# Kernel optimization log

Measured on AMD Instinct MI355X. Metric: run time of the kernel, lower is better.

Reference implementation:

```python
"""Hybrid bidirectional encoder trunk: DEPTH post-norm (DeepNorm) layers.

Each layer:  x <- LN(a*x + 0.5*SwiGLU_1(x))                     (macaron half-step FFN)
             x <- LN(a*x + W_out [A | B | C | D](x W_in))          (parallel head groups)
             x <- LN(a*x + 0.5*SwiGLU_2(x))                     (macaron half-step FFN)
with a = (2*DEPTH)^(1/4).  Head groups (4 heads x 64 = 256 output channels each):
  A: windowed GQA (|t-s| <= 128, banded 128-blocks), learned per-head sink logit, ALiBi
  B: multi-head latent attention (low-rank q / kv, decoupled rotary key), dense bidirectional
  C: GQA with per-head RMS-normalised q/k and 2-D axial rotary over the (t//64, t%64) grid
  D: differential attention (softmax1 - lambda*softmax2) with ALiBi and per-head RMSNorm
Input x: (BATCH, SEQ, D_MODEL) float32.  Output: (BATCH, SEQ, D_MODEL).
"""
import math
import jax, jax.numpy as jnp
from jax import lax

D_MODEL = 1024
BATCH = 2
SEQ = 16384
DEPTH = 4

HEAD_DIM = 64
BLK = 128
GRID_W = 64
WIN_HEADS = 4
WIN_KV_HEADS = 2
WINDOW = 128
MLA_HEADS = 4
MLA_Q_RANK = 256
MLA_KV_RANK = 128
MLA_NOPE = 64
MLA_ROPE = 32
MLA_V = 64
AX_HEADS = 4
AX_KV_HEADS = 2
DIFF_HEADS = 4
DIFF_QK = 32
DIFF_V = 64
A_COLS = (WIN_HEADS + 2 * WIN_KV_HEADS) * HEAD_DIM
B_COLS = MLA_Q_RANK + MLA_KV_RANK + MLA_ROPE
C_COLS = (AX_HEADS + 2 * AX_KV_HEADS) * HEAD_DIM
D_COLS = DIFF_HEADS * (4 * DIFF_QK + DIFF_V)
N_IN = A_COLS + B_COLS + C_COLS + D_COLS
D_MIX = WIN_HEADS * HEAD_DIM + MLA_HEADS * MLA_V + AX_HEADS * HEAD_DIM + DIFF_HEADS * DIFF_V
D_FF = 2816
ROPE_BASE = 10000.0
NORM_EPS = 1e-5
NEG_INF = -1e30


def _layer_norm(x, g, b):
    xf = x.astype(jnp.float32)
    mu = jnp.mean(xf, -1, keepdims=True)
    xc = xf - mu
    var = jnp.mean(xc * xc, -1, keepdims=True)
    y = xc * lax.rsqrt(var + NORM_EPS) * g.astype(jnp.float32) + b.astype(jnp.float32)
    return y.astype(x.dtype)


def _rms_norm(x, g):
    xf = x.astype(jnp.float32)
    y = xf * lax.rsqrt(jnp.mean(xf * xf, -1, keepdims=True) + NORM_EPS)
    return (y * g.astype(jnp.float32)).astype(x.dtype)


def _swiglu(h, w_gu, w_down):
    gate, up = jnp.split(h @ w_gu, 2, axis=-1)
    return (jax.nn.silu(gate) * up) @ w_down


def _alibi_slopes(n):
    return 2.0 ** (-8.0 * (jnp.arange(n, dtype=jnp.float32) + 1.0) / n)


def _rope_angles(pos, dim):
    inv = ROPE_BASE ** (-jnp.arange(0, dim, 2, dtype=jnp.float32) / dim)
    ang = pos.astype(jnp.float32)[:, None] * inv[None, :]
    return jnp.cos(ang), jnp.sin(ang)


def _apply_rope(x, cos, sin):
    c = cos[:, None, :]
    s = sin[:, None, :]
    x1, x2 = jnp.split(x.astype(jnp.float32), 2, axis=-1)
    return jnp.concatenate([x1 * c - x2 * s, x1 * s + x2 * c], -1).astype(x.dtype)


def _dense_attention(q, k, v, scale):
    B, S, Hq, Dk = q.shape
    Hkv = k.shape[2]
    G = Hq // Hkv
    nb = S // BLK
    qb = q.reshape(B, nb, BLK, Hkv, G, Dk).transpose(1, 0, 2, 3, 4, 5)

    def block(qi):
        s = jnp.einsum('bqhgd,bkhd->bhgqk', qi, k).astype(jnp.float32) * scale
        p = jax.nn.softmax(s, axis=-1)
        return jnp.einsum('bhgqk,bkhd->bqhgd', p.astype(v.dtype), v)

    o = lax.map(block, qb)
    return o.transpose(1, 0, 2, 3, 4, 5).reshape(B, S, Hq * v.shape[-1])


def _mixer_window(a, sink, slopes):
    B, S, _ = a.shape
    nb = S // BLK
    G = WIN_HEADS // WIN_KV_HEADS
    q, k, v = jnp.split(a, [WIN_HEADS * HEAD_DIM, (WIN_HEADS + WIN_KV_HEADS) * HEAD_DIM], axis=-1)
    qb = q.reshape(B, nb, BLK, WIN_KV_HEADS, G, HEAD_DIM)

    def band(t):
        tp = jnp.pad(t.reshape(B, S, WIN_KV_HEADS, HEAD_DIM), ((0, 0), (BLK, BLK), (0, 0), (0, 0)))
        tp = tp.reshape(B, nb + 2, BLK, WIN_KV_HEADS, HEAD_DIM)
        return jnp.concatenate([tp[:, :-2], tp[:, 1:-1], tp[:, 2:]], axis=2)

    kw = band(k)
    vw = band(v)
    s = jnp.einsum('bnqhgd,bnkhd->bnhgqk', qb, kw).astype(jnp.float32) * (HEAD_DIM ** -0.5)
    dist = jnp.abs(jnp.arange(BLK)[:, None] - jnp.arange(3 * BLK)[None, :] + BLK)
    kpos = jnp.arange(nb)[:, None] * BLK - BLK + jnp.arange(3 * BLK)[None, :]
    allowed = (dist <= WINDOW)[None] & ((kpos >= 0) & (kpos < S))[:, None, :]
    bias = -slopes.reshape(WIN_KV_HEADS, G, 1, 1) * dist.astype(jnp.float32)
    s = jnp.where(allowed[None, :, None, None], s + bias, NEG_INF)
    sink_logit = jnp.broadcast_to(sink.astype(jnp.float32).reshape(1, 1, WIN_KV_HEADS, G, 1, 1),
                                  s.shape[:-1] + (1,))
    p = jax.nn.softmax(jnp.concatenate([s, sink_logit], axis=-1), axis=-1)[..., :-1]
    o = jnp.einsum('bnhgqk,bnkhd->bnqhgd', p.astype(vw.dtype), vw)
    return o.reshape(B, S, WIN_HEADS * HEAD_DIM)


def _mixer_mla(b, q_norm_g, w_uq, kv_norm_g, w_ukv, pos):
    B, S, _ = b.shape
    c_q, c_kv, k_rope = jnp.split(b, [MLA_Q_RANK, MLA_Q_RANK + MLA_KV_RANK], axis=-1)
    q = (_rms_norm(c_q, q_norm_g) @ w_uq).reshape(B, S, MLA_HEADS, MLA_NOPE + MLA_ROPE)
    kv = (_rms_norm(c_kv, kv_norm_g) @ w_ukv).reshape(B, S, MLA_HEADS, MLA_NOPE + MLA_V)
    cos, sin = _rope_angles(pos, MLA_ROPE)
    q = jnp.concatenate([q[..., :MLA_NOPE], _apply_rope(q[..., MLA_NOPE:], cos, sin)], axis=-1)
    k_r = _apply_rope(k_rope[:, :, None, :], cos, sin)
    k = jnp.concatenate([kv[..., :MLA_NOPE], jnp.broadcast_to(k_r, (B, S, MLA_HEADS, MLA_ROPE))], axis=-1)
    v = kv[..., MLA_NOPE:]
    return _dense_attention(q, k, v, (MLA_NOPE + MLA_ROPE) ** -0.5)


def _mixer_axial(c, q_g, k_g):
    B, S, _ = c.shape
    q, k, v = jnp.split(c, [AX_HEADS * HEAD_DIM, (AX_HEADS + AX_KV_HEADS) * HEAD_DIM], axis=-1)
    q = _rms_norm(q.reshape(B, S, AX_HEADS, HEAD_DIM), q_g)
    k = _rms_norm(k.reshape(B, S, AX_KV_HEADS, HEAD_DIM), k_g)
    v = v.reshape(B, S, AX_KV_HEADS, HEAD_DIM)
    rows = S // GRID_W
    row = jnp.repeat(jnp.arange(rows, dtype=jnp.int32), GRID_W)
    col = jnp.tile(jnp.arange(GRID_W, dtype=jnp.int32), rows)
    half = HEAD_DIM // 2
    cr, sr = _rope_angles(row, half)
    cc, sc = _rope_angles(col, half)

    def axial(t):
        return jnp.concatenate([_apply_rope(t[..., :half], cr, sr), _apply_rope(t[..., half:], cc, sc)], axis=-1)

    return _dense_attention(axial(q), axial(k), v, HEAD_DIM ** -0.5)


def _mixer_diff(d, lam_params, subln_g, slopes, layer_idx):
    B, S, _ = d.shape
    H = DIFF_HEADS
    q, k, v = jnp.split(d, [H * 2 * DIFF_QK, H * 4 * DIFF_QK], axis=-1)
    q = q.reshape(B, S, H, 2, DIFF_QK)
    k = k.reshape(B, S, H, 2, DIFF_QK)
    v = v.reshape(B, S, H, DIFF_V)
    lam_init = 0.8 - 0.6 * math.exp(-0.3 * layer_idx)
    lp = lam_params.astype(jnp.float32)
    lam = jnp.exp(jnp.sum(lp[0] * lp[1])) - jnp.exp(jnp.sum(lp[2] * lp[3])) + lam_init
    nb = S // BLK
    qb = q.reshape(B, nb, BLK, H, 2, DIFF_QK).transpose(1, 0, 2, 3, 4, 5)
    kpos = jnp.arange(S)
    scale = DIFF_QK ** -0.5

    def block(args):
        qi, i = args
        tq = i * BLK + jnp.arange(BLK)
        dist = jnp.abs(tq[:, None] - kpos[None, :]).astype(jnp.float32)
        bias = -slopes[:, None, None] * dist
        s = jnp.einsum('bqhmd,bkhmd->bhmqk', qi, k).astype(jnp.float32) * scale + bias[None, :, None]
        p = jax.nn.softmax(s, axis=-1)
        w = p[:, :, 0] - lam * p[:, :, 1]
        return jnp.einsum('bhqk,bkhd->bqhd', w.astype(v.dtype), v)

    o = lax.map(block, (qb, jnp.arange(nb)))
    o = o.transpose(1, 0, 2, 3, 4).reshape(B, S, H, DIFF_V)
    o = _rms_norm(o, subln_g) * (1.0 - lam_init)
    return o.reshape(B, S, H * DIFF_V)


def _token_mixers(h, w_in, sink, mla_q_norm, mla_w_uq, mla_kv_norm, mla_w_ukv,
                  ax_q_norm, ax_k_norm, diff_lambda, diff_subln, w_out, layer_idx):
    S = h.shape[1]
    proj = h @ w_in
    a, b, c, d = jnp.split(proj, [A_COLS, A_COLS + B_COLS, A_COLS + B_COLS + C_COLS], axis=-1)
    pos = jnp.arange(S, dtype=jnp.int32)
    slopes = _alibi_slopes(WIN_HEADS + DIFF_HEADS)
    o_a = _mixer_window(a, sink, slopes[:WIN_HEADS])
    o_b = _mixer_mla(b, mla_q_norm, mla_w_uq, mla_kv_norm, mla_w_ukv, pos)
    o_c = _mixer_axial(c, ax_q_norm, ax_k_norm)
    o_d = _mixer_diff(d, diff_lambda, diff_subln, slopes[WIN_HEADS:], layer_idx)
    return jnp.concatenate([o_a, o_b, o_c, o_d], axis=-1) @ w_out


def setup_inputs(seed: int = 0) -> dict:
    key = jax.random.key(seed)
    ks = jax.random.split(key, 20)
    f32 = jnp.float32
    beta = (8 * DEPTH) ** -0.25

    def nrm(k, shape, scale):
        return jax.random.normal(k, shape, f32) * scale

    return {
        "x": nrm(ks[0], (BATCH, SEQ, D_MODEL), 1.0),
        "w_in": nrm(ks[1], (DEPTH, D_MODEL, N_IN), D_MODEL ** -0.5),
        "win_sink": nrm(ks[2], (DEPTH, WIN_HEADS), 0.5),
        "mla_q_norm": 1.0 + nrm(ks[3], (DEPTH, MLA_Q_RANK), 0.02),
        "mla_w_uq": nrm(ks[4], (DEPTH, MLA_Q_RANK, MLA_HEADS * (MLA_NOPE + MLA_ROPE)), MLA_Q_RANK ** -0.5),
        "mla_kv_norm": 1.0 + nrm(ks[5], (DEPTH, MLA_KV_RANK), 0.02),
        "mla_w_ukv": nrm(ks[6], (DEPTH, MLA_KV_RANK, MLA_HEADS * (MLA_NOPE + MLA_V)), MLA_KV_RANK ** -0.5),
        "ax_q_norm": 1.0 + nrm(ks[7], (DEPTH, HEAD_DIM), 0.02),
        "ax_k_norm": 1.0 + nrm(ks[8], (DEPTH, HEAD_DIM), 0.02),
        "diff_lambda": nrm(ks[9], (DEPTH, 4, DIFF_QK), 0.1),
        "diff_subln": 1.0 + nrm(ks[10], (DEPTH, DIFF_V), 0.02),
        "w_out": nrm(ks[11], (DEPTH, D_MIX, D_MODEL), beta * D_MIX ** -0.5),
        "ffn_w_gu": nrm(ks[12], (DEPTH, 2, D_MODEL, 2 * D_FF), D_MODEL ** -0.5),
        "ffn_w_down": nrm(ks[13], (DEPTH, 2, D_FF, D_MODEL), beta * D_FF ** -0.5),
        "ln_g": 1.0 + nrm(ks[14], (DEPTH, 3, D_MODEL), 0.02),
        "ln_b": nrm(ks[15], (DEPTH, 3, D_MODEL), 0.02),
    }


def reference(x, w_in, win_sink, mla_q_norm, mla_w_uq, mla_kv_norm, mla_w_ukv,
              ax_q_norm, ax_k_norm, diff_lambda, diff_subln, w_out,
              ffn_w_gu, ffn_w_down, ln_g, ln_b):
    alpha = (2 * DEPTH) ** 0.25
    for l in range(DEPTH):
        x = _layer_norm(alpha * x + 0.5 * _swiglu(x, ffn_w_gu[l, 0], ffn_w_down[l, 0]), ln_g[l, 0], ln_b[l, 0])
        mix = _token_mixers(x, w_in[l], win_sink[l], mla_q_norm[l], mla_w_uq[l], mla_kv_norm[l], mla_w_ukv[l],
                            ax_q_norm[l], ax_k_norm[l], diff_lambda[l], diff_subln[l], w_out[l], l)
        x = _layer_norm(alpha * x + mix, ln_g[l, 1], ln_b[l, 1])
        x = _layer_norm(alpha * x + 0.5 * _swiglu(x, ffn_w_gu[l, 1], ffn_w_down[l, 1]), ln_g[l, 2], ln_b[l, 2])
    return x
```

## Files before the change

kernel.hip:

```cpp
#include <hip/hip_runtime.h>
#include <hip/hip_cooperative_groups.h>
#include <cstdio>
#include <cstdint>
#include <cmath>
namespace cg = cooperative_groups;
namespace pg8 {
#define PG8_LAS __attribute__((address_space(3)))
typedef unsigned short bf16_t;
typedef short bf16x8 __attribute__((ext_vector_type(8)));
typedef float f32x4 __attribute__((ext_vector_type(4)));
typedef unsigned u32x4 __attribute__((ext_vector_type(4)));
constexpr int BM = 256, BK = 64, HALF = 128, HTB = HALF * BK * 2  , STAGE_BYTES = 8 * HTB, NXCD = 8, WGM = 8;

__host__ __device__ __forceinline__ int lds_byte(int r, int c) { const int st = (r >> 4) * 2 + (c >> 5), rr = r & 15, cc = c & 31, ob = rr * 64 + cc * 2; return st * 1024 + (ob ^ (((ob >> 9) & 1) << 5)); }
__host__ __device__ __forceinline__ void stage_rc(int b, int& R, int& C) { const int st = b / 1024, sb = b % 1024, swz = sb ^ (((sb >> 9) & 1) << 5); R = (st >> 1) * 16 + swz / 64; C = (st & 1) * 32 + (swz % 64) / 2; }
__host__ __device__ __forceinline__ int perm32(int rho) { const int n = rho >> 4, i = rho & 15; return 8 * (i >> 2) + 4 * n + (i & 3); }

struct Unit { int pm, pn; };
struct Gemm { const bf16_t* A; const bf16_t* Bt; int M, N, K; };

struct StaticOrder {
    int nM, nN, nwg, G, c;
    __host__ __device__ void init(int M, int N, int G_, int c_) { nM = M / BM; nN = N / BM; nwg = nM * nN; G = G_; c = c_; }
    __host__ __device__ bool next(int i, Unit& u) const {
// ... 444 lines not shown
    }
}

__device__ __forceinline__ void sincos_rev(float ang, float& s, float& c) {
    double d = (double)ang * 0.15915494309189535; d -= __builtin_rint(d); const float f = (float)d;
    s = __builtin_amdgcn_sinf(f); c = __builtin_amdgcn_cosf(f);
}
__device__ __forceinline__ void rope8(float (&v)[8], bool first, float pos, int i0, KP p) {
#pragma unroll
    for (int e = 0; e < 8; ++e) {
        const float other = __shfl_xor(v[e], 2);
        const float inv = i0 ? p->inv32[8 + e] : p->inv32[e];
        float s, c; sincos_rev(pos * inv, s, c);
        v[e] = first ? (v[e] * c - other * s) : (other * s + v[e] * c);
    }
}
__device__ __forceinline__ void prep_phase(KP p, int l, int vcu, int G) {
    const int tid = tid_fresh(), lane = tid & 63, wave = __builtin_amdgcn_readfirstlane(tid >> 6);
    const int gw = vcu * NWAVES + wave, NGW = G * NWAVES;
    bf16_t* proj = (bf16_t*)(p->ws + WS_PROJ); bf16_t* qb = (bf16_t*)(p->ws + WS_QB); bf16_t* kb = (bf16_t*)(p->ws + WS_KB); bf16_t* vb = (bf16_t*)(p->ws + WS_VB);
    float cg[8];
    { const float* gsrc = (lane < 32 ? p->ax_q_norm : p->ax_k_norm) + l * 64 + 8 * (lane & 7);
#pragma unroll
      for (int e = 0; e < 8; ++e) cg[e] = gsrc[e]; }
    float km0 = 0.f, km1 = 0.f;
    float kb0 = 0.f, kb1 = 0.f, kc0 = 0.f, kc1 = 0.f;
    for (int tok = gw; tok < T; tok += NGW) {
        const int t = tok & (SEQ - 1);
        bf16_t* pr = proj + (size_t)tok * NPROJ;
        const int l48 = lane < 48 ? lane : 0, l32 = lane < 32 ? lane : 0, l4 = lane < 4 ? lane : 0;
        const u32x4 in_cq = *(const u32x4*)(pr + PCQ + 8 * l48), in_qup = *(const u32x4*)(pr + PQUP + 8 * l48), in_kv = *(const u32x4*)(pr + PKVUP + 8 * lane);
        const u32x4 in_kr = *(const u32x4*)(pr + PKR + 8 * l4), in_c = *(const u32x4*)(pr + PC + 8 * l48), in_dk = *(const u32x4*)(pr + PD + 256 + 8 * l32);
        { float s = 0.f;
          if (lane < 32) { float v[8]; unpack8(in_dk, v);
#pragma unroll
              for (int e = 0; e < 8; ++e) s += v[e] * v[e]; }
          s += __shfl_xor(s, 1); s += __shfl_xor(s, 2);
          if (tok < SEQ) km0 = fmaxf(km0, s); else km1 = fmaxf(km1, s); }
        float ssq = 0.f;
        if (lane < 48) { float v[8]; unpack8(in_cq, v);
#pragma unroll
            for (int e = 0; e < 8; ++e) ssq += v[e] * v[e]; }
        const float ssq_q = wave_sum(lane < 32 ? ssq : 0.f), ssq_kv = wave_sum(lane >= 32 ? ssq : 0.f);
        const float rstd_q = 1.f / sqrtf(ssq_q * (1.f / 256.f) + NORM_EPS), rstd_kv = 1.f / sqrtf(ssq_kv * (1.f / 128.f) + NORM_EPS);
        {
            const int r = lane % 12; float v[8];
            unpack8(in_qup, v);
#pragma unroll
            for (int e = 0; e < 8; ++e) v[e] = (lane < 48) ? v[e] * rstd_q : 0.f;
            float w[8];
#pragma unroll
            for (int e = 0; e < 8; ++e) w[e] = v[e];
            rope8(w, r < 10, (float)t, 8 * (r & 1), p);
            const bool isr = (r >= 8); const float qs = 0.10206207261596575f;
#pragma unroll
            for (int e = 0; e < 8; ++e) v[e] = (isr ? w[e] : v[e]) * qs;
            if (lane < 48) *(u32x4*)(qb + (size_t)tok * 384 + 8 * lane) = pack8(v);
        }
        float nope2;
        {
            float v[8]; unpack8(in_kv, v);
#pragma unroll
            for (int e = 0; e < 8; ++e) v[e] *= rstd_kv;
            const int hd = lane >> 4, r = lane & 15;
            { float s = 0.f;
#pragma unroll
              for (int e = 0; e < 8; ++e) s += v[e] * v[e];
              s = (r < 8) ? s : 0.f; s += __shfl_xor(s, 1); s += __shfl_xor(s, 2); s += __shfl_xor(s, 4); nope2 = s; }
            if (r < 8) *(u32x4*)(kb + (size_t)tok * 384 + hd * 96 + 8 * r) = pack8(v);
            else *(u32x4*)(vb + (size_t)tok * 256 + hd * 64 + 8 * (r - 8)) = pack8(v);
        }
        {
            float v[8]; unpack8(in_kr, v);
            rope8(v, (lane & 3) < 2, (float)t, 8 * (lane & 1), p);
            { float s = 0.f;
#pragma unroll
              for (int e = 0; e < 8; ++e) s += v[e] * v[e];
              s = (lane < 4) ? s : 0.f; s += __shfl_xor(s, 1); s += __shfl_xor(s, 2);
              const float kk = nope2 + __shfl(s, 0);
              if (tok < SEQ) kb0 = fmaxf(kb0, kk); else kb1 = fmaxf(kb1, kk); }
            if (lane < 4) { const u32x4 w = pack8(v);
#pragma unroll
                for (int hd = 0; hd < 4; ++hd) *(u32x4*)(kb + (size_t)tok * 384 + hd * 96 + 64 + 8 * lane) = w; }
        }
        {
            float v[8]; unpack8(in_c, v);
            float s = 0.f;
#pragma unroll
            for (int e = 0; e < 8; ++e) s += v[e] * v[e];
            s += __shfl_xor(s, 1); s += __shfl_xor(s, 2); s += __shfl_xor(s, 4);
            const float rs = 1.f / sqrtf(s * (1.f / 64.f) + NORM_EPS);
#pragma unroll
            for (int e = 0; e < 8; ++e) v[e] = v[e] * rs * cg[e];
            const int r = lane & 7; const float pos = (r < 4) ? (float)(t >> 6) : (float)(t & 63);
            rope8(v, (r & 3) < 2, pos, 8 * (r & 1), p);
            { float s2 = 0.f;
#pragma unroll
              for (int e = 0; e < 8; ++e) s2 += v[e] * v[e];
              s2 += __shfl_xor(s2, 1); s2 += __shfl_xor(s2, 2); s2 += __shfl_xor(s2, 4);
              if (tok < SEQ) kc0 = fmaxf(kc0, s2); else kc1 = fmaxf(kc1, s2); }
            if (lane < 32) {
#pragma unroll
                for (int e = 0; e < 8; ++e) v[e] *= 0.125f; }
            if (lane < 48) *(u32x4*)(pr + PC + 8 * lane) = pack8(v);
        }
    }
    unsigned* kmw = (unsigned*)(p->ws + WS_KMAX) + l * 32;
    if (lane < 32 && (lane & 3) == 0) { atomicMax(kmw + (lane >> 2), __builtin_bit_cast(unsigned, km0)); atomicMax(kmw + 8 + (lane >> 2), __builtin_bit_cast(unsigned, km1)); }
    if ((lane & 15) == 0) { atomicMax(kmw + 16 + (lane >> 4), __builtin_bit_cast(unsigned, kb0)); atomicMax(kmw + 20 + (lane >> 4), __builtin_bit_cast(unsigned, kb1)); }
    if (lane == 32 || lane == 40) { atomicMax(kmw + 24 + ((lane - 32) >> 3), __builtin_bit_cast(unsigned, kc0)); atomicMax(kmw + 26 + ((lane - 32) >> 3), __builtin_bit_cast(unsigned, kc1)); }
}

#ifndef ATT_TYPES
#define ATT_TYPES 15
#endif
namespace att {
typedef float f32x2 __attribute__((ext_vector_type(2)));
constexpr int VPITCH = 144, KBUF = 64 * 208, VBUF = 64 * VPITCH;
constexpr int ATT_LDS = 2 * KBUF + 2 * VBUF;
constexpr float RESCALE_T = 5.0f;
__device__ __forceinline__ s16x4 vtr(const LAS char* p) { return __builtin_bit_cast(s16x4, __builtin_amdgcn_ds_read_tr16_b64_v4i16((LAS s16x4*)p)); }
__device__ __forceinline__ void xhalf_swap(float m, float& a, float& b) {
    a = m; b = m;
    asm volatile("s_nop 1\n\tv_permlane32_swap_b32 %0, %1\n\ts_nop 1" : "+v"(a), "+v"(b));
}
__device__ __forceinline__ float xhalf_max(float m) { float a, b; xhalf_swap(m, a, b); return fmaxf(a, b); }
__device__ __forceinline__ float xhalf_sum(float m) { float a, b; xhalf_swap(m, a, b); return a + b; }
__device__ __forceinline__ float max3f(float a, float b, float c) { return fmaxf(fmaxf(a, b), c); }
__device__ __forceinline__ float fma_s(float a, float b, float c) { float r; asm("v_fma_f32 %0, %1, %2, %3" : "=v"(r) : "v"(a), "s"(b), "v"(c)); return r; }
__device__ __forceinline__ float add_s(float a, float b) { float r; asm("v_add_f32_e32 %0, %1, %2" : "=v"(r) : "v"(a), "v"(b)); return r; }
__device__ __forceinline__ float mul_s(float a, float b) { float r; asm("v_mul_f32_e32 %0, %1, %2" : "=v"(r) : "v"(a), "v"(b)); return r; }
#define ATT_MFMA(a, b, c) __builtin_amdgcn_mfma_f32_32x32x16_bf16((a), (b), (c), 0, 0, 0)

template <int DK, int MODE, bool INIT = true, bool TRACK = (MODE == 2)>
__device__ __forceinline__ void flash_pass(LAS char* lds, const bf16_t* __restrict__ Qg, int qp, const bf16_t* __restrict__ Kg, int kp, const bf16_t* __restrict__ Vg, int vp,
                                           const bf16_t* __restrict__ AUGg, int q0, int a0, int nA, int b0, int nt, float slope, f32x16& O0, f32x16& O1, float& Mout, float& Lout) {
    constexpr int DKL = DK + (MODE == 1 ? 16 : 0);
    constexpr int KPITCH = DKL * 2 + 16, NKC = 8 * DKL, CPR = DKL / 8, NKS = DK / 16;
    constexpr bool HAS_K1 = NKC > 512;
    constexpr int DUMMY = 2 * KBUF + 2 * VBUF;
    const int tid = tid_fresh(), lane = tid & 63, r32 = lane & 31, hi = lane >> 5; const int wid = __builtin_amdgcn_readfirstlane(tid >> 6);
    const int qrow = q0 + wid * 32 + r32;
    bf16x8 qf[NKS];
#pragma unroll
    for (int ks = 0; ks < NKS; ++ks) qf[ks] = *(const bf16x8*)(Qg + (size_t)qrow * qp + 16 * ks + 8 * hi);
    const int kc1 = tid + 512;
    const bool k0v = tid < NKC, k1v = HAS_K1 && kc1 < NKC;
    const int kr0 = k0v ? tid / CPR : 0, kcc0 = k0v ? tid % CPR : 0, kr1 = k1v ? kc1 / CPR : 0, kcc1 = k1v ? kc1 % CPR : 0, vr = tid >> 3, vcc = tid & 7;
    const bf16_t* kg0; size_t kst0;
    if (MODE == 1 && kcc0 >= DK / 8) { kg0 = AUGg + (size_t)kr0 * 64 + 8 * (kcc0 - DK / 8); kst0 = (size_t)64 * 64; } else { kg0 = Kg + (size_t)kr0 * kp + 8 * kcc0; kst0 = (size_t)64 * kp; }
    const bf16_t* kg1 = Kg + (size_t)kr1 * kp + 8 * kcc1; const size_t kst1 = (size_t)64 * kp;
    const bf16_t* vg = Vg + (size_t)vr * vp + 8 * vcc; const size_t vst = (size_t)64 * vp;
    const int kl0 = k0v ? kr0 * KPITCH + 16 * kcc0 : -1, kl1 = k1v ? kr1 * KPITCH + 16 * kcc1 : -1, vl = 2 * KBUF + vr * VPITCH + 16 * vcc;
    u32x4 rk0 = {0u, 0u, 0u, 0u}, rk1 = {0u, 0u, 0u, 0u}, rv = {0u, 0u, 0u, 0u};
#define ATT_KT(i) ((i) < nA ? a0 + (i) : b0 + ((i) - nA))
#define ATT_LOADK(kt) do { const size_t t_ = (size_t)(kt); rk0 = *(const u32x4*)(kg0 + t_ * kst0); if (HAS_K1) rk1 = *(const u32x4*)(kg1 + t_ * kst1); } while (0)
#define ATT_LOADV(kt) do { rv = *(const u32x4*)(vg + (size_t)(kt) * vst); } while (0)
#define ATT_STOREK(buf) do { *(LAS u32x4*)(lds + (kl0 >= 0 ? (buf) * KBUF + kl0 : DUMMY + tid * 16)) = rk0; if (HAS_K1) *(LAS u32x4*)(lds + (kl1 >= 0 ? (buf) * KBUF + kl1 : DUMMY + tid * 16)) = rk1; } while (0)
#define ATT_STOREV(buf) do { *(LAS u32x4*)(lds + (buf) * VBUF + vl) = rv; } while (0)
    const int q4 = (lane & 15) >> 2, p4 = lane & 3, b16 = (lane >> 4) & 1;
    const int vbase = 2 * KBUF + (4 * hi + q4) * VPITCH + 32 * b16 + 8 * p4;
    const int kbase = r32 * KPITCH + 16 * hi;
    const int qw = q0 + wid * 32;
    const float stq = slope * (float)qrow;
    const bf16x8 qzero = {0, 0, 0, 0, 0, 0, 0, 0};
    bf16x8 qpos = qzero, qneg = qzero;
    if (MODE == 1 && hi == 0) { qpos[0] = (short)0x3F80; qpos[1] = (short)0x3F80; qneg[0] = (short)0xBF80; qneg[1] = (short)0xBF80; }
    constexpr int NKF = NKS + (MODE == 1 ? 1 : 0);
    constexpr int KPRE = NKF > 4 ? 4 : NKF;
    bf16x8 kfa[NKF], kfb[NKF];
#define ATT_KREAD(kbuf, f0, f1) do { const LAS char* Kb_ = lds + (kbuf) * KBUF + kbase; \
        _Pragma("unroll") for (int ks_ = (f0); ks_ < (f1); ++ks_) { kfa[ks_] = *(const LAS bf16x8*)(Kb_ + 32 * ks_); kfb[ks_] = *(const LAS bf16x8*)(Kb_ + 32 * KPITCH + 32 * ks_); } } while (0)
#define ATT_QKM(sa, sb, side) do { \
        _Pragma("unroll") for (int e_ = 0; e_ < 16; ++e_) { sa[e_] = 0.f; sb[e_] = 0.f; } \
        _Pragma("unroll") for (int ks_ = 0; ks_ < NKS; ++ks_) { sa = ATT_MFMA(kfa[ks_], qf[ks_], sa); sb = ATT_MFMA(kfb[ks_], qf[ks_], sb); } \
        if (MODE == 1) { const bf16x8 qa_ = (side) < 0 ? qpos : ((side) > 0 ? qneg : qzero); sa = ATT_MFMA(kfa[NKS], qa_, sa); sb = ATT_MFMA(kfb[NKS], qa_, sb); } } while (0)
#define ATT_QK(sa, sb, kbuf, side) do { ATT_KREAD(kbuf, 0, NKF); ATT_QKM(sa, sb, side); } while (0)
    bf16x8 vfa[4], vfb[4];
#define ATT_VREAD(vbuf) do { const LAS char* Vb_ = lds + (vbuf) * VBUF + vbase; \
        _Pragma("unroll") for (int j_ = 0; j_ < 4; ++j_) { const LAS char* vp0_ = Vb_ + (16 * j_) * VPITCH; \
            { const s16x4 lo_ = vtr(vp0_), hh_ = vtr(vp0_ + 8 * VPITCH); vfa[j_] = __builtin_shufflevector(lo_, hh_, 0, 1, 2, 3, 4, 5, 6, 7); } \
            { const s16x4 lo_ = vtr(vp0_ + 64), hh_ = vtr(vp0_ + 8 * VPITCH + 64); vfb[j_] = __builtin_shufflevector(lo_, hh_, 0, 1, 2, 3, 4, 5, 6, 7); } } } while (0)
#define ATT_PVM() do { _Pragma("unroll") for (int j_ = 0; j_ < 4; ++j_) { O0 = ATT_MFMA(vfa[j_], pf[j_ >> 1][j_ & 1], O0); O1 = ATT_MFMA(vfb[j_], pf[j_ >> 1][j_ & 1], O1); } } while (0)
#define ATT_PV(vbuf) do { ATT_VREAD(vbuf); ATT_PVM(); } while (0)
#define ATT_SIDE(kt) ((MODE != 1) ? 0 : (((kt) * 64 + 63 < qw) ? -1 : (((kt) * 64 > qw + 31) ? 1 : 0)))
    ATT_LOADK(ATT_KT(0)); ATT_STOREK(0);
    ATT_LOADK(ATT_KT(1)); ATT_STOREK(1);
    ATT_STOREV(1);
    __syncthreads();
    float M = (INIT && TRACK) ? -1e20f : Mout, L = INIT ? 0.f : Lout;
    if (INIT) {
#pragma unroll
        for (int i = 0; i < 16; ++i) { O0[i] = 0.f; O1[i] = 0.f; } }
    bf16x8 pf[2][2];
#pragma unroll
    for (int kb = 0; kb < 2; ++kb)
#pragma unroll
        for (int st = 0; st < 2; ++st) pf[kb][st] = qzero;
    f32x16 s0, s1, n0, n1;
    int side_cur = ATT_SIDE(ATT_KT(0));
    ATT_QK(s0, s1, 0, side_cur);
#pragma unroll
    for (int e = 0; e < 16; ++e) { n0[e] = 0.f; n1[e] = 0.f; }
    __syncthreads();
    constexpr int NMF = 2 * NKS + (MODE == 1 ? 2 : 0) + 8;
#define ATT_ITER(i, C0, C1, N0, N1, HASN, HASK2) do { \
        const int kt = ATT_KT(i); \
        if (HASK2) ATT_LOADK(ATT_KT((i) + 2)); \
        ATT_LOADV(kt); \
        if (HASN) ATT_KREAD(((i) + 1) & 1, 0, KPRE); \
        const int k0 = kt * 64; \
          \
        float rc = 0.f; \
        if (MODE == 1) { \
            if (side_cur != 0) rc = side_cur < 0 ? -stq : stq; \
            else { const float dbase = (float)(k0 + 4 * hi - qrow); \
                _Pragma("unroll") for (int e = 0; e < 16; ++e) { const float c = (float)((e & 3) + 8 * (e >> 2)); \
                    C0[e] = fmaf(-slope, fabsf(dbase + c), C0[e]); C1[e] = fmaf(-slope, fabsf(dbase + (c + 32.f)), C1[e]); } } \
        } \
        if (MODE == 2) { const float dbase = (float)(k0 + 4 * hi - qrow); \
            _Pragma("unroll") for (int e = 0; e < 16; ++e) { const float c = (float)((e & 3) + 8 * (e >> 2)); \
                const float d0 = fabsf(dbase + c), d1 = fabsf(dbase + (c + 32.f)); \
                C0[e] = (d0 <= 128.f) ? fmaf(-slope, d0, C0[e]) : -1e30f; C1[e] = (d1 <= 128.f) ? fmaf(-slope, d1, C1[e]) : -1e30f; } } \
        if (TRACK) { \
        float mx = max3f(C0[0], C1[0], C0[1]); \
        _Pragma("unroll") for (int e = 1; e < 15; e += 2) { mx = max3f(mx, C1[e], C0[e + 1]); mx = max3f(mx, C1[e + 1], C0[e + 2]); } \
        mx = fmaxf(mx, C1[15]); \
        const float mt = xhalf_max(mx) + rc;                     \
        if (__builtin_amdgcn_ballot_w64(mt > M + RESCALE_T) != 0ull) {         \
            ATT_PV(((i) + 1) & 1); \
            _Pragma("unroll") for (int kb = 0; kb < 2; ++kb) _Pragma("unroll") for (int st = 0; st < 2; ++st) pf[kb][st] = qzero; \
            const float Mn = fmaxf(M, mt); const float alpha = __builtin_amdgcn_exp2f((M - Mn) * LOG2E); M = Mn; \
            L *= alpha; \
            _Pragma("unroll") for (int e = 0; e < 16; ++e) { O0[e] *= alpha; O1[e] *= alpha; }        \
        } } \
          \
        const int side_next = HASN ? ATT_SIDE(ATT_KT((i) + 1)) : 0; \
        if (HASN) ATT_KREAD(((i) + 1) & 1, KPRE, NKF); \
        ATT_VREAD(((i) + 1) & 1); \
        if (HASN) ATT_QKM(N0, N1, side_next); \
        ATT_PVM();                                   \
        const float cc = (rc - M) * LOG2E; \
        float ps = 0.f;                                          \
        float ps1 = 0.f; \
        _Pragma("unroll") for (int e = 0; e < 16; ++e) { float t0 = __builtin_fmaf(C0[e], LOG2E, cc), t1 = __builtin_fmaf(C1[e], LOG2E, cc); \
            asm("" : "+v"(t0)); asm("" : "+v"(t1));                 \
            C0[e] = __builtin_amdgcn_exp2f(t0); C1[e] = __builtin_amdgcn_exp2f(t1); \
            float u0 = ps + C0[e], u1 = ps1 + C1[e]; asm("" : "+v"(u0)); asm("" : "+v"(u1)); ps = u0; ps1 = u1; } \
        L += ps + ps1; \
        _Pragma("unroll") for (int st = 0; st < 2; ++st) { u32x4 w0, w1; \
            w0.x = pkbf(C0[8 * st + 0], C0[8 * st + 1]); w0.y = pkbf(C0[8 * st + 2], C0[8 * st + 3]); w0.z = pkbf(C0[8 * st + 4], C0[8 * st + 5]); w0.w = pkbf(C0[8 * st + 6], C0[8 * st + 7]); \
            w1.x = pkbf(C1[8 * st + 0], C1[8 * st + 1]); w1.y = pkbf(C1[8 * st + 2], C1[8 * st + 3]); w1.z = pkbf(C1[8 * st + 4], C1[8 * st + 5]); w1.w = pkbf(C1[8 * st + 6], C1[8 * st + 7]); \
            pf[0][st] = __builtin_bit_cast(bf16x8, w0); pf[1][st] = __builtin_bit_cast(bf16x8, w1); } \
        side_cur = side_next; \
        if (HASN) { __builtin_amdgcn_sched_group_barrier(0x100, 8, 0);        \
            _Pragma("unroll") for (int g_ = 0; g_ < NMF; ++g_) { __builtin_amdgcn_sched_group_barrier(0x008, 1, 0); __builtin_amdgcn_sched_group_barrier(0x100, 2, 0); __builtin_amdgcn_sched_group_barrier(0x002, 6, 0); } } \
        if (HASK2) ATT_STOREK((i) & 1); \
        ATT_STOREV((i) & 1); \
        __syncthreads(); } while (0)
    for (int i = 0; i + 2 < nt; i += 2) {
        ATT_ITER(i, s0, s1, n0, n1, true, true);
        ATT_ITER(i + 1, n0, n1, s0, s1, true, true);
    }
    ATT_ITER(nt - 2, s0, s1, n0, n1, true, false);
    ATT_ITER(nt - 1, n0, n1, s0, s1, false, false);
    ATT_PV((nt - 1) & 1);
    __syncthreads();
#undef ATT_ITER
#undef ATT_LOADK
#undef ATT_LOADV
#undef ATT_STOREK
#undef ATT_STOREV
#undef ATT_KT
#undef ATT_QK
#undef ATT_PV
#undef ATT_KREAD
#undef ATT_QKM
#undef ATT_VREAD
#undef ATT_PVM
#undef ATT_SIDE
    Mout = M; Lout = L;
}

template <int NE> __device__ __forceinline__ float row_norm2(const bf16_t* qrow_ptr) {
    float s = 0.f;
#pragma unroll
    for (int c = 0; c < NE / 8; ++c) { float v[8]; unpack8(((const u32x4*)qrow_ptr)[c], v);
#pragma unroll
        for (int e = 0; e < 8; ++e) s += v[e] * v[e]; }
    return s;
}
__device__ __forceinline__ void store_o(bf16_t* orow, const f32x16& O0, const f32x16& O1, int hi) {
#pragma unroll
    for (int g = 0; g < 4; ++g) {
        u32x2 w0, w1; w0.x = pkbf(O0[4 * g], O0[4 * g + 1]); w0.y = pkbf(O0[4 * g + 2], O0[4 * g + 3]); w1.x = pkbf(O1[4 * g], O1[4 * g + 1]); w1.y = pkbf(O1[4 * g + 2], O1[4 * g + 3]);
        *(u32x2*)(orow + 8 * g + 4 * hi) = w0; *(u32x2*)(orow + 32 + 8 * g + 4 * hi) = w1;
    }
}

__device__ __forceinline__ void attn_phase(KP p, int l, LAS char* lds, int vcu, int G) {
    const int tid = tid_fresh(), lane = tid & 63, r32 = lane & 31, hi = lane >> 5; const int wid = __builtin_amdgcn_readfirstlane(tid >> 6);
    const bf16_t* proj = (const bf16_t*)(p->ws + WS_PROJ); const bf16_t* qb = (const bf16_t*)(p->ws + WS_QB); const bf16_t* kb = (const bf16_t*)(p->ws + WS_KB); const bf16_t* vb = (const bf16_t*)(p->ws + WS_VB);
    const bf16_t* aug = (const bf16_t*)(p->ws + WS_AUG);
    bf16_t* mix = (bf16_t*)(p->ws + WS_MIX);
    float lam;
    { const float* lp = p->diff_lambda + l * 128; const float a = (lane < 32) ? lp[lane] * lp[32 + lane] : 0.f, b2 = (lane < 32) ? lp[64 + lane] * lp[96 + lane] : 0.f;
      lam = expf(wave_sum(a)) - expf(wave_sum(b2)) + p->lam_init[l]; }
    const float one_m_li = 1.f - p->lam_init[l];
    for (int u = vcu; u < 2048; u += G) {
        if (!((ATT_TYPES >> (u >> 9)) & 1)) continue;
        const int type = u >> 9, idx = u & 511, bh = idx >> 6, qblk = idx & 63, b = bh >> 2, hd = bh & 3, q0 = qblk * 256;
        const int qrow = q0 + wid * 32 + r32;
        const size_t tok0 = (size_t)b * SEQ;
        bf16_t* orow = mix + (tok0 + qrow) * DM;
        f32x16 O0, O1; float M, L;
        if (type == 0) {
            const int bD = idx >> 8, hD = ((idx >> 6) & 3) ^ (bD ? 3 : 0);
            const size_t tokD = (size_t)bD * SEQ;
            bf16_t* orowD = mix + (tokD + qrow) * DM;
            const float slope = __builtin_amdgcn_exp2f(-(float)(5 + hD));
            const bf16_t* base = proj + tokD * NPROJ + PD;
            const int d0 = q0 / 64;
            LAS float* asave = (LAS float*)(lds + 65536) + tid;
#pragma unroll 1
            for (int mp = 0; mp < 2; ++mp) {
                const bf16_t* Qm = base + 64 * hD + 32 * mp; const bf16_t* Km = base + 256 + 64 * hD + 32 * mp; const bf16_t* Vm = base + 512 + 64 * hD;
                const float kmax = sqrtf(__builtin_bit_cast(float, ((const unsigned*)(p->ws + WS_KMAX))[l * 32 + bD * 8 + hD * 2 + mp]));
                const float bound = sqrtf(row_norm2<32>(Qm + (size_t)qrow * NPROJ)) * kmax * 1.01f;
                M = bound;
                flash_pass<32, 1, true>(lds, Qm, NPROJ, Km, NPROJ, Vm, NPROJ, aug + 16 * hD, q0, d0, 4, 0, 4, slope, O0, O1, M, L);
                float dc = (bound + 32.f - (M + __logf(fmaxf(xhalf_sum(L), 1e-37f)))) / slope;
                dc = fminf(fmaxf(dc, 0.f), 1.0e8f);
#pragma unroll
                for (int o = 1; o < 64; o <<= 1) dc = fmaxf(dc, __shfl_xor(dc, o));
                LAS float* red = (LAS float*)(lds + ATT_LDS + 16384);
                if (lane == 0) red[wid] = dc;
                __syncthreads();
#pragma unroll
                for (int w = 0; w < 8; ++w) dc = fmaxf(dc, red[w]);
                __syncthreads();
                const int dci = (int)dc + 1;
                const int lo_key = q0 - dci - 63;
                int ktlo = lo_key <= 0 ? 0 : (lo_key + 63) / 64; int kthi = (q0 + 255 + dci) / 64; if (kthi > SEQ / 64 - 1) kthi = SEQ / 64 - 1;
                if (ktlo > d0) ktlo = d0; if (kthi < d0 + 3) kthi = d0 + 3;
                if (((kthi - ktlo + 1) & 1) != 0) { if (ktlo > 0) --ktlo; else ++kthi; }
                const int nR = kthi - (d0 + 3), nL = d0 - ktlo;
                if (nR + nL > 0) flash_pass<32, 1, false>(lds, Qm, NPROJ, Km, NPROJ, Vm, NPROJ, aug + 16 * hD, q0, d0 + 4, nR, ktlo, nR + nL, slope, O0, O1, M, L);
                if (mp == 0) { const float i1 = 1.f / xhalf_sum(L);
#pragma unroll
                    for (int i = 0; i < 16; ++i) { asave[(2 * i) * NTHREADS] = O0[i] * i1; asave[(2 * i + 1) * NTHREADS] = O1[i] * i1; } }
            }
            const float i2 = lam / xhalf_sum(L);
            float ss = 0.f;
            f32x16 A0, A1;
#pragma unroll
            for (int i = 0; i < 16; ++i) { A0[i] = asave[(2 * i) * NTHREADS] - O0[i] * i2; A1[i] = asave[(2 * i + 1) * NTHREADS] - O1[i] * i2; ss += A0[i] * A0[i] + A1[i] * A1[i]; }
            ss = xhalf_sum(ss);
            const float rs = one_m_li / sqrtf(ss * (1.f / 64.f) + NORM_EPS);
            const float* sg = p->diff_subln + l * 64;
#pragma unroll
            for (int i = 0; i < 16; ++i) { const int dv = (i & 3) + 8 * (i >> 2) + 4 * hi; A0[i] *= rs * sg[dv]; A1[i] *= rs * sg[32 + dv]; }
            store_o(orowD + 768 + 64 * hD, A0, A1, hi);
        } else if (type == 1) {
            M = sqrtf(row_norm2<96>(qb + (tok0 + qrow) * 384 + 96 * hd) * __builtin_bit_cast(float, ((const unsigned*)(p->ws + WS_KMAX))[l * 32 + 16 + b * 4 + hd])) * 1.01f;
            flash_pass<96, 0>(lds, qb + tok0 * 384 + 96 * hd, 384, kb + tok0 * 384 + 96 * hd, 384, vb + tok0 * 256 + 64 * hd, 256, nullptr, q0, q0 / 64, SEQ / 64 - q0 / 64, 0, SEQ / 64, 0.f, O0, O1, M, L);
            const float il = 1.f / xhalf_sum(L);
#pragma unroll
            for (int i = 0; i < 16; ++i) { O0[i] *= il; O1[i] *= il; }
            store_o(orow + 256 + 64 * hd, O0, O1, hi);
        } else if (type == 2) {
            const bf16_t* base = proj + tok0 * NPROJ + PC; const int hk = hd >> 1;
            M = sqrtf(row_norm2<64>(base + (size_t)qrow * NPROJ + 64 * hd) * __builtin_bit_cast(float, ((const unsigned*)(p->ws + WS_KMAX))[l * 32 + 24 + b * 2 + hk])) * 1.01f;
            flash_pass<64, 0>(lds, base + 64 * hd, NPROJ, base + 256 + 64 * hk, NPROJ, base + 384 + 64 * hk, NPROJ, nullptr, q0, q0 / 64, SEQ / 64 - q0 / 64, 0, SEQ / 64, 0.f, O0, O1, M, L);
            const float il = 1.f / xhalf_sum(L);
#pragma unroll
            for (int i = 0; i < 16; ++i) { O0[i] *= il; O1[i] *= il; }
            store_o(orow + 512 + 64 * hd, O0, O1, hi);
        } else {
            const bf16_t* base = proj + tok0 * NPROJ + PA; const int hk = hd >> 1;
            const float slope = __builtin_amdgcn_exp2f(-(float)(1 + hd));
            const int kt0 = (q0 >= 128) ? (q0 - 128) / 64 : 0; int kt1 = (q0 + 256 + 128) / 64; if (kt1 > SEQ / 64) kt1 = SEQ / 64;
            flash_pass<64, 2>(lds, base + 64 * hd, NPROJ, base + 256 + 64 * hk, NPROJ, base + 384 + 64 * hk, NPROJ, nullptr, q0, kt0, kt1 - kt0, 0, kt1 - kt0, slope, O0, O1, M, L);
            const float sink = p->win_sink[l * 4 + hd];
            const float il = 1.f / (xhalf_sum(L) + __builtin_amdgcn_exp2f((sink - M) * LOG2E));
#pragma unroll
            for (int i = 0; i < 16; ++i) { O0[i] *= il; O1[i] *= il; }
            store_o(orow + 64 * hd, O0, O1, hi);
        }
    }
}
}

#define XB_TMO      128
#define XB_XCNT(j)  (256  + 64 * (j))
#define XB_XSUB(j)  (1280 + 64 * (j))
#define XB_XGEN(j)  (2304 + 64 * (j))
#define XB_TOP      3328
#define XB_TOPGEN   3392
#define XCD_BAR_WORDS 3456
#define XB_SPIN_CAP (1u << 18)

__device__ __forceinline__ unsigned xb_ld(unsigned* p)              { return __hip_atomic_load(p, __ATOMIC_RELAXED, __HIP_MEMORY_SCOPE_AGENT); }
__device__ __forceinline__ unsigned xb_add(unsigned* p, unsigned v) { return __hip_atomic_fetch_add(p, v, __ATOMIC_RELAXED, __HIP_MEMORY_SCOPE_AGENT); }
__device__ __forceinline__ unsigned xb_xcc_id() { return (unsigned)__builtin_amdgcn_s_getreg((3 << 11) | 20) & 0xFu; }
#define XB_SPIN(cond, bar) do { unsigned _sp = 0; while (cond) { __builtin_amdgcn_s_sleep(1); \
    if ((++_sp & 255u) == 0u) { if (xb_ld(&(bar)[XB_TMO])) break; if (_sp > XB_SPIN_CAP) { atomicAdd(&(bar)[XB_TMO], 1u); break; } } } } while (0)

struct XcdBarrier {
    unsigned* bar; unsigned x;
    volatile LAS unsigned* st;
};

__device__ __forceinline__ XcdBarrier xcd_barrier_post(unsigned* bar, volatile LAS unsigned* st) {
    XcdBarrier b; b.bar = bar; b.x = xb_xcc_id(); b.st = st;
    if (threadIdx.x == 0) (void)xb_add(&bar[XB_XCNT(b.x)], 1u);
    return b;
}
__device__ __forceinline__ void xcd_barrier_complete(unsigned* bar, unsigned x, unsigned& nloc, unsigned& nx) {
    const unsigned G = gridDim.x * gridDim.y * gridDim.z;
    unsigned sum, cnt, mine, sp = 0u;
    for (;;) {
        sum = 0u; cnt = 0u; mine = 0u;
#pragma unroll
        for (unsigned j = 0; j < 16; ++j) { const unsigned c = xb_ld(&bar[XB_XCNT(j)]); sum += c; cnt += (c > 0u) ? 1u : 0u; mine = (j == x) ? c : mine; }
        if (sum == G) break;
        __builtin_amdgcn_s_sleep(1);
        if ((++sp & 255u) == 0u) { if (xb_ld(&bar[XB_TMO])) break; if (sp > XB_SPIN_CAP) { atomicAdd(&bar[XB_TMO], 1u); break; } }
    }
    nloc = mine > 0u ? mine : 1u; nx = cnt > 0u ? cnt : 1u;
}

__device__ __forceinline__ void xcd_barrier(const XcdBarrier& b) {
    asm volatile("s_waitcnt vmcnt(0)" ::: "memory");
    __syncthreads();
    if (threadIdx.x == 0) {
        unsigned* bar = b.bar;
        __builtin_amdgcn_s_waitcnt(0);
        unsigned nloc = b.st[0], nx = b.st[1];
        if (nloc == 0u) { xcd_barrier_complete(bar, b.x, nloc, nx); b.st[0] = nloc; b.st[1] = nx; }
        const unsigned old = xb_add(&bar[XB_XSUB(b.x)], 1u);
        const unsigned gen = old / nloc;
        if (old + 1u == (gen + 1u) * nloc) {
            __builtin_amdgcn_fence(__ATOMIC_RELEASE, "agent");
            asm volatile("s_waitcnt vmcnt(0)" ::: "memory");
            const unsigned og = xb_add(&bar[XB_TOP], 1u);
            const unsigned tg = og / nx;
            if (og + 1u == (tg + 1u) * nx) xb_add(&bar[XB_TOPGEN], 1u);
            else XB_SPIN(xb_ld(&bar[XB_TOPGEN]) == tg, bar);
            __builtin_amdgcn_fence(__ATOMIC_ACQUIRE, "agent");
            xb_add(&bar[XB_XGEN(b.x)], 1u);
            asm volatile("s_waitcnt vmcnt(0)" ::: "memory");
        } else {
            XB_SPIN(xb_ld(&bar[XB_XGEN(b.x)]) == gen, bar);
            __builtin_amdgcn_fence(__ATOMIC_ACQUIRE, "agent");
            asm volatile("s_waitcnt vmcnt(0)" ::: "memory");
        }
    }
    __syncthreads();
}

#define GRID_SYNC_CG() do { asm volatile("s_waitcnt vmcnt(0) lgkmcnt(0)" ::: "memory"); grid.sync(); __builtin_amdgcn_fence(__ATOMIC_ACQUIRE, "agent"); } while (0)
#define XB_ST ((volatile LAS unsigned*)(lds + LDS_BYTES - 64))
#define GRID_SYNC() do { GETP(pb_); XcdBarrier xb_; xb_.bar = (unsigned*)(pb_->ws + WS_BAR); xb_.x = xb_xcc_id(); xb_.st = XB_ST; xcd_barrier(xb_); } while (0)
#ifndef PH_MASK
#define PH_MASK 255
#endif
__global__ void __launch_bounds__(NTHREADS, 2) mega_fwd(Params p_by_value) {
    extern __shared__ __attribute__((aligned(16))) unsigned char lds_raw[];
    cg::grid_group grid = cg::this_grid();
    LAS unsigned char* lds = (LAS unsigned char*)lds_raw;
#define VCU(G_, bx_) (((G_) % 8 == 0) ? ((bx_) % 8) * ((G_) / 8) + (bx_) / 8 : (bx_))
    const float alpha = 1.681792830507429f;
#define STATS(s_) ((float*)(p->ws + WS_STATS) + (size_t)(s_) * T * 2)
#define C1(l_, off_) ((const float*)(p->ws + WS_C12) + (l_) * C12_L + (off_))
#define C2(l_, off_) ((const float*)(p->ws + WS_C12) + C2_OFF + (l_) * C12_L + (off_))

    if (threadIdx.x < 16) ((LAS unsigned*)(lds + LDS_BYTES - 64))[threadIdx.x] = 0u;
    __syncthreads();
    { GETP(p); (void)xcd_barrier_post((unsigned*)(p->ws + WS_BAR), XB_ST); }
    if (PH_MASK & 1) { GETP(p); const int G = gridDim.x, bx = blockIdx.x; phase0(p, lds, VCU(G, bx), G); }
    GRID_SYNC_CG();
#pragma unroll 1
    for (int li = 0; li < DEPTH; ++li) {
#pragma unroll 1
        for (int fi = 0; fi < 2; ++fi) {
            if (fi == 1) {
                if (PH_MASK & 2) { GETP(p); int l = li; asm volatile("" : "+s"(l)); const int G = gridDim.x, bx = blockIdx.x;
                  pg8::Gemm g{(const bf16_t*)(p->ws + WS_XB), (const bf16_t*)(p->ws + WS_WIN) + l * WIN_L, T, NPROJ, DM}; pg8::StaticOrder S; S.init(T, NPROJ, G, bx);
                  pg8::EpiStoreBf16LN E{(bf16_t*)(p->ws + WS_PROJ), NPROJ, STATS(3 * l), C1(l, 2 * NGU), C2(l, 2 * NGU)};
                  pg8::gemm_phase<pg8::EpiStoreBf16LN, pg8::StaticOrder, true, true>(lds, g, S, E); }
                GRID_SYNC();
                if (PH_MASK & 4) { GETP(p); int l = li; asm volatile("" : "+s"(l)); const int G = gridDim.x, bx = blockIdx.x; prep_phase(p, l, VCU(G, bx), G); }
                GRID_SYNC();
                if (PH_MASK & 8) { GETP(p); int l = li; asm volatile("" : "+s"(l)); const int G = gridDim.x, bx = blockIdx.x; att::attn_phase(p, l, (LAS char*)lds, VCU(G, bx), G); }
                GRID_SYNC();
                if (PH_MASK & 16) { GETP(p); int l = li; asm volatile("" : "+s"(l)); const int G = gridDim.x, bx = blockIdx.x;
                  pg8::Gemm g{(const bf16_t*)(p->ws + WS_MIX), (const bf16_t*)(p->ws + WS_WOUT) + l * WOUT_L, T, DM, DM}; pg8::StaticOrder S; S.init(T, DM, G, bx);
                  pg8::EpiResidLN<true> E{nullptr, p->out, p->ws, p->ln_g + (3 * l) * DM, p->ln_b + (3 * l) * DM, 3 * l, alpha, 1.0f};
                  pg8::gemm_phase<pg8::EpiResidLN<true>, pg8::StaticOrder, true, true>(lds, g, S, E); }
                GRID_SYNC();
            }
            if (PH_MASK & 64) { GETP(p); int l = li, f = fi; asm volatile("" : "+s"(l), "+s"(f)); const int G = gridDim.x, bx = blockIdx.x;
              const int s = 3 * l + 2 * f - 1;
              pg8::Gemm g{(const bf16_t*)(p->ws + WS_XB), (const bf16_t*)(p->ws + WS_WGU) + l * WGU_L + f * WGU_F, T, NGU, DM}; pg8::StaticOrder S; S.init(T, NGU, G, bx);
// ... 44 lines not shown
```

Measured before the change: 16.08 ms.

## Deepen flash-attention K/V prefetch to three tiles with double register buffers

Restructures the flash_pass software pipeline so K tiles are fetched three iterations ahead and V one iteration ahead, using two alternating register sets (A/B) instead of one. The aim is to hide more global-memory latency behind the MFMA work of each key tile. The loop epilogue is lengthened to four peeled iterations. The diff-attention tile count is padded so a tile count of six is never used, and the lambda computation is moved inside the per-unit loop to reduce register pressure. This raises VGPR use and may add a little redundant work.

```diff
diff --git a/kernel.hip b/kernel.hip
--- a/kernel.hip
+++ b/kernel.hip
@@ -620,12 +620,12 @@
     const bf16_t* kg1 = Kg + (size_t)kr1 * kp + 8 * kcc1; const size_t kst1 = (size_t)64 * kp;
     const bf16_t* vg = Vg + (size_t)vr * vp + 8 * vcc; const size_t vst = (size_t)64 * vp;
     const int kl0 = k0v ? kr0 * KPITCH + 16 * kcc0 : -1, kl1 = k1v ? kr1 * KPITCH + 16 * kcc1 : -1, vl = 2 * KBUF + vr * VPITCH + 16 * vcc;
-    u32x4 rk0 = {0u, 0u, 0u, 0u}, rk1 = {0u, 0u, 0u, 0u}, rv = {0u, 0u, 0u, 0u};
+    u32x4 rk0A = {0u, 0u, 0u, 0u}, rk1A = {0u, 0u, 0u, 0u}, rvA = {0u, 0u, 0u, 0u}, rk0B = {0u, 0u, 0u, 0u}, rk1B = {0u, 0u, 0u, 0u}, rvB = {0u, 0u, 0u, 0u};
 #define ATT_KT(i) ((i) < nA ? a0 + (i) : b0 + ((i) - nA))
-#define ATT_LOADK(kt) do { const size_t t_ = (size_t)(kt); rk0 = *(const u32x4*)(kg0 + t_ * kst0); if (HAS_K1) rk1 = *(const u32x4*)(kg1 + t_ * kst1); } while (0)
-#define ATT_LOADV(kt) do { rv = *(const u32x4*)(vg + (size_t)(kt) * vst); } while (0)
-#define ATT_STOREK(buf) do { *(LAS u32x4*)(lds + (kl0 >= 0 ? (buf) * KBUF + kl0 : DUMMY + tid * 16)) = rk0; if (HAS_K1) *(LAS u32x4*)(lds + (kl1 >= 0 ? (buf) * KBUF + kl1 : DUMMY + tid * 16)) = rk1; } while (0)
-#define ATT_STOREV(buf) do { *(LAS u32x4*)(lds + (buf) * VBUF + vl) = rv; } while (0)
+#define ATT_LOADK(X, kt) do { const size_t t_ = (size_t)(kt); rk0##X = *(const u32x4*)(kg0 + t_ * kst0); if (HAS_K1) rk1##X = *(const u32x4*)(kg1 + t_ * kst1); } while (0)
+#define ATT_LOADV(X, kt) do { rv##X = *(const u32x4*)(vg + (size_t)(kt) * vst); } while (0)
+#define ATT_STOREK(X, buf) do { *(LAS u32x4*)(lds + (kl0 >= 0 ? (buf) * KBUF + kl0 : DUMMY + tid * 16)) = rk0##X; if (HAS_K1) *(LAS u32x4*)(lds + (kl1 >= 0 ? (buf) * KBUF + kl1 : DUMMY + tid * 16)) = rk1##X; } while (0)
+#define ATT_STOREV(X, buf) do { *(LAS u32x4*)(lds + (buf) * VBUF + vl) = rv##X; } while (0)
     const int q4 = (lane & 15) >> 2, p4 = lane & 3, b16 = (lane >> 4) & 1;
     const int vbase = 2 * KBUF + (4 * hi + q4) * VPITCH + 32 * b16 + 8 * p4;
     const int kbase = r32 * KPITCH + 16 * hi;
@@ -652,9 +652,9 @@
 #define ATT_PVM() do { _Pragma("unroll") for (int j_ = 0; j_ < 4; ++j_) { O0 = ATT_MFMA(vfa[j_], pf[j_ >> 1][j_ & 1], O0); O1 = ATT_MFMA(vfb[j_], pf[j_ >> 1][j_ & 1], O1); } } while (0)
 #define ATT_PV(vbuf) do { ATT_VREAD(vbuf); ATT_PVM(); } while (0)
 #define ATT_SIDE(kt) ((MODE != 1) ? 0 : (((kt) * 64 + 63 < qw) ? -1 : (((kt) * 64 > qw + 31) ? 1 : 0)))
-    ATT_LOADK(ATT_KT(0)); ATT_STOREK(0);
-    ATT_LOADK(ATT_KT(1)); ATT_STOREK(1);
-    ATT_STOREV(1);
+    ATT_LOADK(A, ATT_KT(0)); ATT_LOADK(B, ATT_KT(1)); ATT_STOREV(B, 1);
+    ATT_STOREK(A, 0); ATT_STOREK(B, 1);
+    ATT_LOADK(A, ATT_KT(2)); ATT_LOADV(A, ATT_KT(0));
     __syncthreads();
     float M = (INIT && TRACK) ? -1e20f : Mout, L = INIT ? 0.f : Lout;
     if (INIT) {
@@ -672,10 +672,10 @@
     for (int e = 0; e < 16; ++e) { n0[e] = 0.f; n1[e] = 0.f; }
     __syncthreads();
     constexpr int NMF = 2 * NKS + (MODE == 1 ? 2 : 0) + 8;
-#define ATT_ITER(i, C0, C1, N0, N1, HASN, HASK2) do { \
+#define ATT_ITER(i, C0, C1, N0, N1, LS, SS, HASN, HASK2, HASK3) do { \
         const int kt = ATT_KT(i); \
-        if (HASK2) ATT_LOADK(ATT_KT((i) + 2)); \
-        ATT_LOADV(kt); \
+        if (HASK3) ATT_LOADK(LS, ATT_KT((i) + 3)); \
+        if (HASN) ATT_LOADV(LS, ATT_KT((i) + 1)); \
         if (HASN) ATT_KREAD(((i) + 1) & 1, 0, KPRE); \
         const int k0 = kt * 64; \
           \
@@ -723,15 +723,17 @@
         side_cur = side_next; \
         if (HASN) { __builtin_amdgcn_sched_group_barrier(0x100, 8, 0);        \
             _Pragma("unroll") for (int g_ = 0; g_ < NMF; ++g_) { __builtin_amdgcn_sched_group_barrier(0x008, 1, 0); __builtin_amdgcn_sched_group_barrier(0x100, 2, 0); __builtin_amdgcn_sched_group_barrier(0x002, 6, 0); } } \
-        if (HASK2) ATT_STOREK((i) & 1); \
-        ATT_STOREV((i) & 1); \
+        if (HASK2) ATT_STOREK(SS, (i) & 1); \
+        ATT_STOREV(SS, (i) & 1); \
         __syncthreads(); } while (0)
-    for (int i = 0; i + 2 < nt; i += 2) {
-        ATT_ITER(i, s0, s1, n0, n1, true, true);
-        ATT_ITER(i + 1, n0, n1, s0, s1, true, true);
-    }
-    ATT_ITER(nt - 2, s0, s1, n0, n1, true, false);
-    ATT_ITER(nt - 1, n0, n1, s0, s1, false, false);
+    for (int i = 0; i + 4 < nt; i += 2) {
+        ATT_ITER(i, s0, s1, n0, n1, B, A, true, true, true);
+        ATT_ITER(i + 1, n0, n1, s0, s1, A, B, true, true, true);
+    }
+    ATT_ITER(nt - 4, s0, s1, n0, n1, B, A, true, true, true);
+    ATT_ITER(nt - 3, n0, n1, s0, s1, A, B, true, true, false);
+    ATT_ITER(nt - 2, s0, s1, n0, n1, B, A, true, false, false);
+    ATT_ITER(nt - 1, n0, n1, s0, s1, A, B, false, false, false);
     ATT_PV((nt - 1) & 1);
     __syncthreads();
 #undef ATT_ITER
@@ -767,16 +769,12 @@
 }
 
 __device__ __forceinline__ void attn_phase(KP p, int l, LAS char* lds, int vcu, int G) {
-    const int tid = tid_fresh(), lane = tid & 63, r32 = lane & 31, hi = lane >> 5; const int wid = __builtin_amdgcn_readfirstlane(tid >> 6);
     const bf16_t* proj = (const bf16_t*)(p->ws + WS_PROJ); const bf16_t* qb = (const bf16_t*)(p->ws + WS_QB); const bf16_t* kb = (const bf16_t*)(p->ws + WS_KB); const bf16_t* vb = (const bf16_t*)(p->ws + WS_VB);
     const bf16_t* aug = (const bf16_t*)(p->ws + WS_AUG);
     bf16_t* mix = (bf16_t*)(p->ws + WS_MIX);
-    float lam;
-    { const float* lp = p->diff_lambda + l * 128; const float a = (lane < 32) ? lp[lane] * lp[32 + lane] : 0.f, b2 = (lane < 32) ? lp[64 + lane] * lp[96 + lane] : 0.f;
-      lam = expf(wave_sum(a)) - expf(wave_sum(b2)) + p->lam_init[l]; }
-    const float one_m_li = 1.f - p->lam_init[l];
     for (int u = vcu; u < 2048; u += G) {
         if (!((ATT_TYPES >> (u >> 9)) & 1)) continue;
+        const int tid = tid_fresh(), lane = tid & 63, r32 = lane & 31, hi = lane >> 5; const int wid = __builtin_amdgcn_readfirstlane(tid >> 6);
         const int type = u >> 9, idx = u & 511, bh = idx >> 6, qblk = idx & 63, b = bh >> 2, hd = bh & 3, q0 = qblk * 256;
         const int qrow = q0 + wid * 32 + r32;
         const size_t tok0 = (size_t)b * SEQ;
@@ -812,12 +810,17 @@
                 int ktlo = lo_key <= 0 ? 0 : (lo_key + 63) / 64; int kthi = (q0 + 255 + dci) / 64; if (kthi > SEQ / 64 - 1) kthi = SEQ / 64 - 1;
                 if (ktlo > d0) ktlo = d0; if (kthi < d0 + 3) kthi = d0 + 3;
                 if (((kthi - ktlo + 1) & 1) != 0) { if (ktlo > 0) --ktlo; else ++kthi; }
+                if (kthi - ktlo + 1 == 6) { if (ktlo >= 2) ktlo -= 2; else kthi += 2; }
                 const int nR = kthi - (d0 + 3), nL = d0 - ktlo;
                 if (nR + nL > 0) flash_pass<32, 1, false>(lds, Qm, NPROJ, Km, NPROJ, Vm, NPROJ, aug + 16 * hD, q0, d0 + 4, nR, ktlo, nR + nL, slope, O0, O1, M, L);
                 if (mp == 0) { const float i1 = 1.f / xhalf_sum(L);
 #pragma unroll
                     for (int i = 0; i < 16; ++i) { asave[(2 * i) * NTHREADS] = O0[i] * i1; asave[(2 * i + 1) * NTHREADS] = O1[i] * i1; } }
             }
+            float lam;
+            { const float* lp = p->diff_lambda + l * 128; const float a = (lane < 32) ? lp[lane] * lp[32 + lane] : 0.f, b2 = (lane < 32) ? lp[64 + lane] * lp[96 + lane] : 0.f;
+              lam = expf(wave_sum(a)) - expf(wave_sum(b2)) + p->lam_init[l]; }
+            const float one_m_li = 1.f - p->lam_init[l];
             const float i2 = lam / xhalf_sum(L);
             float ss = 0.f;
             f32x16 A0, A1;
```

Result: faster. 15.66 ms (-2.6%).
